# Performance work log

Measured on AMD Instinct MI355X. Metric: run time of the kernel, lower is better.

## Reference

```python
"""Hybrid decoder trunk: 4 interleaved layers (dilated sliding-window attention / HGRN2).

Each layer is one pre-RMSNorm mixer sub-layer with a Mamba-style widened branch:
  h = RMSNorm(x)
  [mixer columns | memory-query columns | gate] = h @ W_in          (one combined projection)
  y = concat(token_mixer(..), memory_cross_attention(..)) * silu(gate)
  x = x + y @ W_out                                                (one output projection)
Layers 0,2 (l mod 2 == 0): LongNet-style dilated causal sliding-window attention,
  head groups (window, dilation) = (128,1), (512,4), (2048,16), keys gathered by stride,
  group outputs merged per head by their softmax denominators.
Layers 1,3 (l mod 2 == 1): HGRN2 gated linear recurrence with state expansion, chunkwise.
Every layer also cross-attends (4 heads) into 256 memory tokens.

Inputs:  x (BATCH, SEQ, D_MODEL) f32, mem (BATCH, 256, D_MODEL) f32, positions (BATCH, SEQ) int32.
Output:  (BATCH, SEQ, D_MODEL).
"""
import math
import jax, jax.numpy as jnp
from jax import lax

D_MODEL = 1024
BATCH = 16
SEQ = 2048
DEPTH = 4

HEAD_DIM = 128
ROT_DIM = HEAD_DIM // 4
ROPE_THETA = 500000.0
DIL_PAIRS = ((128, 1), (512, 4), (2048, 16))
N_GROUPS = len(DIL_PAIRS)
A_HEADS = D_MODEL // HEAD_DIM
A_WIDTH = A_HEADS * HEAD_DIM
A_QKV = N_GROUPS * A_WIDTH
B_HEADS = D_MODEL // HEAD_DIM
B_KEY = 128
B_VAL = 128
B_WIDTH = B_HEADS * B_VAL
CHUNK = 64
MEM_LEN = 256
MEM_HEADS = 4
MEM_WIDTH = MEM_HEADS * HEAD_DIM
MIX_WIDTH = A_WIDTH + MEM_WIDTH
IN_A = 3 * A_QKV + MEM_WIDTH + MIX_WIDTH
IN_B = 3 * B_HEADS * B_KEY + MEM_WIDTH + MIX_WIDTH
N_A_LAYERS = (DEPTH + 1) // 2
N_B_LAYERS = DEPTH // 2
EPS = 1e-6
ATTN_SCALE = 1.0 / math.sqrt(HEAD_DIM)


def rms_norm(x, g):
    xf = x.astype(jnp.float32)
    y = xf * lax.rsqrt(jnp.mean(xf * xf, axis=-1, keepdims=True) + EPS)
    return (y * g.astype(jnp.float32)).astype(x.dtype)


def rotary_tables(positions):
    inv_freq = ROPE_THETA ** (-jnp.arange(0, ROT_DIM, 2, dtype=jnp.float32) / ROT_DIM)
    ang = positions.astype(jnp.float32)[..., None] * inv_freq
    return jnp.cos(ang), jnp.sin(ang)


def apply_partial_rotary(x, cos, sin):
    xf = x.astype(jnp.float32)
    half = ROT_DIM // 2
    x1, x2, rest = xf[..., :half], xf[..., half:ROT_DIM], xf[..., ROT_DIM:]
    out = jnp.concatenate([x1 * cos - x2 * sin, x2 * cos + x1 * sin, rest], axis=-1)
    return out.astype(x.dtype)


def dilated_window_attention(q, k, v, dilation, n_back):
    """Causal dilated sliding window: query t sees t, t-d, ..., t-n_back*d.
    q, k, v: (B, S, H, D). Returns out (B, S, H, D) and log-denominator (B, S, H) f32."""
    B, S, H, Dh = q.shape
    span = dilation * n_back
    Sp = -(-S // span) * span
    nb = Sp // span

    def to_blocks(t):
        t = jnp.pad(t, ((0, 0), (0, Sp - S), (0, 0), (0, 0)))
        return t.reshape(B, nb, n_back, dilation, H, Dh).transpose(0, 3, 1, 2, 4, 5)

    qb, kb, vb = to_blocks(q), to_blocks(k), to_blocks(v)
    shift = lambda t: jnp.pad(t, ((0, 0), (0, 0), (1, 0), (0, 0), (0, 0), (0, 0)))[:, :, :-1]
    kc = jnp.concatenate([shift(kb), kb], axis=3)
    vc = jnp.concatenate([shift(vb), vb], axis=3)
    s = jnp.einsum('brcqhd,brckhd->brchqk', qb, kc).astype(jnp.float32) * ATTN_SCALE
    i = jnp.arange(n_back)[:, None]
    j = jnp.arange(2 * n_back)[None, :]
    dist = n_back + i - j
    band = (dist >= 0) & (dist <= n_back)
    c = jnp.arange(nb)[:, None, None]
    valid = band[None] & ((c * n_back + j[None] - n_back) >= 0)
    valid = valid[None, None, :, None]
    s = jnp.where(valid, s, -jnp.inf)
    m = jnp.max(s, axis=-1, keepdims=True)
    p = jnp.exp(s - m)
    den = jnp.sum(p, axis=-1, keepdims=True)
    o = jnp.einsum('brchqk,brckhd->brcqhd', p.astype(v.dtype), vc).astype(jnp.float32)
    o = o / jnp.moveaxis(den, 3, 4)
    lse = (m + jnp.log(den))[..., 0]
    o = o.transpose(0, 2, 3, 1, 4, 5).reshape(B, Sp, H, Dh)[:, :S]
    lse = lse.transpose(0, 2, 4, 1, 3).reshape(B, Sp, H)[:, :S]
    return o, lse


def dilated_mixer(cols, cos, sin, q_gain, k_gain):
    B, S, _ = cols.shape
    qkv = cols.reshape(B, S, 3, N_GROUPS, A_HEADS, HEAD_DIM)
    q = rms_norm(qkv[:, :, 0], q_gain[:, None, :])
    k = rms_norm(qkv[:, :, 1], k_gain[:, None, :])
    v = qkv[:, :, 2]
    cos5, sin5 = cos[:, :, None, None, :], sin[:, :, None, None, :]
    q = apply_partial_rotary(q, cos5, sin5)
    k = apply_partial_rotary(k, cos5, sin5)
    outs, lses = [], []
    for g, (window, dil) in enumerate(DIL_PAIRS):
        o, lse = dilated_window_attention(q[:, :, g], k[:, :, g], v[:, :, g], dil, window // dil)
        outs.append(o)
        lses.append(lse)
    alpha = jax.nn.softmax(jnp.stack(lses, axis=0), axis=0)
    o = jnp.sum(alpha[..., None] * jnp.stack(outs, axis=0), axis=0)
    return o.reshape(B, S, A_WIDTH).astype(cols.dtype)


def gla_chunk_scan(q, k, v, log_f):
    """S_t = diag(f_t) S_{t-1} + k_t^T v_t ; o_t = q_t S_t. Inputs (B, S, H, d) f32."""
    B, S, H, dk = q.shape
    dv = v.shape[-1]
    nc = S // CHUNK
    to_c = lambda t: t.reshape(B, nc, CHUNK, H, t.shape[-1]).transpose(1, 0, 3, 2, 4)
    qc, kc, vc = to_c(q), to_c(k), to_c(v)
    G = jnp.cumsum(to_c(log_f), axis=3)
    causal = jnp.tril(jnp.ones((CHUNK, CHUNK), dtype=bool))[..., None]

    def step(state, inp):
        qt, kt, vt, Gt = inp
        o_inter = jnp.einsum('bhtk,bhkv->bhtv', qt * jnp.exp(Gt), state)
        diff = Gt[:, :, :, None, :] - Gt[:, :, None, :, :]
        decay = jnp.where(causal, jnp.exp(jnp.where(causal, diff, 0.0)), 0.0)
        attn = jnp.einsum('bhtk,bhsk,bhtsk->bhts', qt, kt, decay)
        o_intra = jnp.einsum('bhts,bhsv->bhtv', attn, vt)
        g_last = Gt[:, :, -1:, :]
        k_dec = kt * jnp.exp(g_last - Gt)
        new_state = jnp.exp(g_last[:, :, 0, :])[..., None] * state + jnp.einsum('bhsk,bhsv->bhkv', k_dec, vt)
        return new_state, o_inter + o_intra

    init = jnp.zeros((B, H, dk, dv), jnp.float32)
    _, o = lax.scan(step, init, (qc, kc, vc, G))
    return o.transpose(1, 0, 3, 2, 4).reshape(B, S, H, dv)


def hgrn2_mixer(cols, lb, o_gain):
    B, S, _ = cols.shape
    w = B_HEADS * B_KEY
    q = cols[..., :w].astype(jnp.float32)
    f = cols[..., w:2 * w].astype(jnp.float32)
    iv = cols[..., 2 * w:].astype(jnp.float32)
    log_f = jnp.logaddexp(jnp.log(lb), jnp.log1p(-lb) + jax.nn.log_sigmoid(f))
    k = (1.0 - lb) * jax.nn.sigmoid(-f)
    sh = lambda t, d: t.reshape(B, S, B_HEADS, d)
    o = gla_chunk_scan(sh(q, B_KEY), sh(k, B_KEY), sh(iv, B_VAL), sh(log_f, B_KEY))
    o = rms_norm(o, o_gain)
    return o.reshape(B, S, B_WIDTH).astype(cols.dtype)


def memory_cross_attention(q_cols, mem, mem_gain, w_kv, q_gain, k_gain):
    B, S, _ = q_cols.shape
    M = mem.shape[1]
    kv = rms_norm(mem, mem_gain) @ w_kv
    km = rms_norm(kv[..., :MEM_WIDTH].reshape(B, M, MEM_HEADS, HEAD_DIM), k_gain)
    vm = kv[..., MEM_WIDTH:].reshape(B, M, MEM_HEADS, HEAD_DIM)
    qm = rms_norm(q_cols.reshape(B, S, MEM_HEADS, HEAD_DIM), q_gain)
    s = jnp.einsum('bshd,bmhd->bhsm', qm, km).astype(jnp.float32) * ATTN_SCALE
    p = jax.nn.softmax(s, axis=-1)
    o = jnp.einsum('bhsm,bmhd->bshd', p.astype(vm.dtype), vm)
    return o.reshape(B, S, MEM_WIDTH)


def setup_inputs(seed: int = 0) -> dict:
    key = jax.random.key(seed)
    ks = jax.random.split(key, 16)
    nrm = lambda k, shape, scale: jax.random.normal(k, shape, jnp.float32) * scale
    gain = lambda k, shape: 1.0 + 0.05 * jax.random.normal(k, shape, jnp.float32)
    x = nrm(ks[0], (BATCH, SEQ, D_MODEL), 1.0)
    mem = nrm(ks[1], (BATCH, MEM_LEN, D_MODEL), 1.0)
    offsets = jax.random.randint(ks[2], (BATCH, 1), 0, 4096, dtype=jnp.int32)
    positions = offsets + jnp.arange(SEQ, dtype=jnp.int32)[None, :]
    return {
        "x": x,
        "mem": mem,
        "positions": positions,
        "norm_gain": gain(ks[3], (DEPTH, D_MODEL)),
        "w_in_a": nrm(ks[4], (N_A_LAYERS, D_MODEL, IN_A), D_MODEL ** -0.5),
        "q_gain_a": gain(ks[5], (N_A_LAYERS, N_GROUPS, HEAD_DIM)),
        "k_gain_a": gain(ks[6], (N_A_LAYERS, N_GROUPS, HEAD_DIM)),
        "w_out_a": nrm(ks[7], (N_A_LAYERS, MIX_WIDTH, D_MODEL), MIX_WIDTH ** -0.5),
        "w_in_b": nrm(ks[8], (N_B_LAYERS, D_MODEL, IN_B), D_MODEL ** -0.5),
        "lb_logits": nrm(ks[9], (DEPTH, B_HEADS * B_KEY), 0.5),
        "o_gain_b": gain(ks[10], (N_B_LAYERS, B_VAL)),
        "w_out_b": nrm(ks[11], (N_B_LAYERS, MIX_WIDTH, D_MODEL), MIX_WIDTH ** -0.5),
        "mem_norm_gain": gain(ks[12], (DEPTH, D_MODEL)),
        "w_mem_kv": nrm(ks[13], (DEPTH, D_MODEL, 2 * MEM_WIDTH), D_MODEL ** -0.5),
        "mem_q_gain": gain(ks[14], (DEPTH, HEAD_DIM)),
        "mem_k_gain": gain(ks[15], (DEPTH, HEAD_DIM)),
    }


def reference(x, mem, positions, norm_gain, w_in_a, q_gain_a, k_gain_a, w_out_a,
              w_in_b, lb_logits, o_gain_b, w_out_b, mem_norm_gain, w_mem_kv,
              mem_q_gain, mem_k_gain):
    cos, sin = rotary_tables(positions)
    sm = jax.nn.softmax(lb_logits.astype(jnp.float32), axis=0)
    lower_bounds = jnp.cumsum(sm, axis=0) - sm[0:1]
    for l in range(DEPTH):
        j = l // 2
        h = rms_norm(x, norm_gain[l])
        if l % 2 == 0:
            cols = h @ w_in_a[j]
            mix = dilated_mixer(cols[..., :3 * A_QKV], cos, sin, q_gain_a[j], k_gain_a[j])
            q_mem = cols[..., 3 * A_QKV:3 * A_QKV + MEM_WIDTH]
            gate = cols[..., 3 * A_QKV + MEM_WIDTH:]
            w_out = w_out_a[j]
        else:
            cols = h @ w_in_b[j]
            wb = 3 * B_HEADS * B_KEY
            mix = hgrn2_mixer(cols[..., :wb], lower_bounds[l], o_gain_b[j])
            q_mem = cols[..., wb:wb + MEM_WIDTH]
            gate = cols[..., wb + MEM_WIDTH:]
            w_out = w_out_b[j]
        mem_out = memory_cross_attention(q_mem, mem, mem_norm_gain[l], w_mem_kv[l],
                                         mem_q_gain[l], mem_k_gain[l])
        y = jnp.concatenate([mix, mem_out], axis=-1) * jax.nn.silu(gate)
        x = x + y @ w_out
    return x
```

## Files before the change

kernel.hip:

```cpp
#include <hip/hip_runtime.h>
#include <hip/hip_cooperative_groups.h>
#include <cstdio>
namespace cg = cooperative_groups;

#define DI __device__ __forceinline__
#define LAS __attribute__((address_space(3)))
typedef unsigned short bf16_t;
typedef short bf16x8 __attribute__((ext_vector_type(8)));
typedef short s16x4 __attribute__((ext_vector_type(4)));
typedef float f32x4 __attribute__((ext_vector_type(4)));
typedef unsigned u32x4 __attribute__((ext_vector_type(4)));
typedef unsigned u32x2 __attribute__((ext_vector_type(2)));

constexpr int T_TOK = 32768, DM = 1024, SEQ = 2048;
constexpr int IN_A = 11264, IN_B = 5120, MIXW = 1536;
constexpr int NTHREADS = 512;
constexpr int LDS_BYTES = 149504;
constexpr int SSQ_LDS_OFF = 131072;
constexpr float EPS = 1e-6f;
constexpr float QSCALE = 0.12751743082459868f;
constexpr float LN2 = 0.6931471805599453f;

constexpr size_t WS_WIN  = 0;
constexpr size_t WS_WOUT = WS_WIN + (size_t)IN_A * DM * 2;
// ... 295 lines not shown
    for (int row0 = (bid * 8 + wave) * 4; row0 < nrows; row0 += nb * 32) {
        f32x4 v[4][4];
#pragma unroll
        for (int r = 0; r < 4; ++r) { const f32x4* src = (const f32x4*)(x + (size_t)(row0 + r) * DM);
#pragma unroll
            for (int i = 0; i < 4; ++i) v[r][i] = src[lane + 64 * i]; }
#pragma unroll
        for (int r = 0; r < 4; ++r) {
            float ss = 0.f;
#pragma unroll
            for (int i = 0; i < 4; ++i) ss += v[r][i][0] * v[r][i][0] + v[r][i][1] * v[r][i][1] + v[r][i][2] * v[r][i][2] + v[r][i][3] * v[r][i][3];
#pragma unroll
            for (int o = 32; o >= 1; o >>= 1) ss += __shfl_xor(ss, o);
            const float rstd = rsqrtf(ss * (1.f / DM) + EPS);
#pragma unroll
            for (int i = 0; i < 4; ++i) { u32x2 w; w.x = pk2(v[r][i][0] * rstd, v[r][i][1] * rstd); w.y = pk2(v[r][i][2] * rstd, v[r][i][3] * rstd);
                *(u32x2*)(xn + (size_t)(row0 + r) * DM + (lane + 64 * i) * 4) = w; }
        }
    }
}

DI void prep_rows(const float* x, bf16_t* xn, float* ssq, int nrows, int bid, int nb) {
    const int tid_ = launder_tid(); const int wave = tid_ >> 6, lane = tid_ & 63;
    for (int row0 = (bid * 8 + wave) * 4; row0 < nrows; row0 += nb * 32) {
        f32x4 v[4][4];
#pragma unroll
        for (int r = 0; r < 4; ++r) { const f32x4* src = (const f32x4*)(x + (size_t)(row0 + r) * DM);
#pragma unroll
            for (int i = 0; i < 4; ++i) v[r][i] = src[lane + 64 * i]; }
#pragma unroll
        for (int r = 0; r < 4; ++r) {
            float ss = 0.f;
#pragma unroll
            for (int i = 0; i < 4; ++i) { u32x2 w; w.x = pk2(v[r][i][0], v[r][i][1]); w.y = pk2(v[r][i][2], v[r][i][3]);
                *(u32x2*)(xn + (size_t)(row0 + r) * DM + (lane + 64 * i) * 4) = w;
                const float b0 = bflo(w.x), b1 = bfhi(w.x), b2 = bflo(w.y), b3 = bfhi(w.y); ss += (b0 * b0 + b1 * b1) + (b2 * b2 + b3 * b3); }
#pragma unroll
            for (int o = 32; o >= 1; o >>= 1) ss += __shfl_xor(ss, o);
            if (lane < 16) ssq[(size_t)(row0 + r) * 16 + lane] = (lane == 0) ? ss : 0.f;
        }
    }
}

constexpr int KVS = 272;
template <int NT, bool DIL>
DI void attn_core(LAS unsigned char* Kl, LAS unsigned char* Vl, const bf16x8 (&qf)[4], int k0, int qi, bool noprev, int flip, f32x4 (&o)[8], float& m_out, float& l_out) {
    const int lane = launder_tid() & 63, l15 = lane & 15, quad = lane >> 4;
    f32x4 s[NT];
#pragma unroll
    for (int kt = 0; kt < NT; ++kt) {
        s[kt] = (f32x4){0.f, 0.f, 0.f, 0.f};
        LAS unsigned char* kp = Kl + ((k0 + 16 * kt + l15) ^ flip) * KVS + quad * 16;
#pragma unroll
        for (int ks = 0; ks < 4; ++ks) { const bf16x8 kf = *(const LAS bf16x8*)(kp + ks * 64); s[kt] = mfma16(kf, qf[ks], s[kt]); }
    }
    float m = -INFINITY;
#pragma unroll
    for (int kt = 0; kt < NT; ++kt)
#pragma unroll
        for (int r = 0; r < 4; ++r) {
            if (DIL) {
                const int j = k0 + 16 * kt + 4 * quad + r; bool valid = true;
                if (kt == 0) valid = valid && (j >= qi);
                if (kt == NT - 1) valid = valid && (j <= qi + 128);
                if (noprev) valid = valid && (j >= 128);
                if (kt == 0 || kt == NT - 1 || noprev) s[kt][r] = valid ? s[kt][r] : -INFINITY; }
            m = fmaxf(m, s[kt][r]);
        }
    m = fmaxf(m, __shfl_xor(m, 16)); m = fmaxf(m, __shfl_xor(m, 32));
    float l = 0.f;
#pragma unroll
    for (int kt = 0; kt < NT; ++kt)
#pragma unroll
        for (int r = 0; r < 4; ++r) { const float p = __builtin_amdgcn_exp2f(s[kt][r] - m); l += p; s[kt][r] = p; }
    l += __shfl_xor(l, 16); l += __shfl_xor(l, 32);
#pragma unroll
    for (int dt = 0; dt < 8; ++dt) o[dt] = (f32x4){0.f, 0.f, 0.f, 0.f};
    constexpr int NP = (NT + 1) / 2;
#pragma unroll
    for (int pp = 0; pp < NP; ++pp) {
        u32x4 pw; pw.x = pk2(s[2 * pp][0], s[2 * pp][1]); pw.y = pk2(s[2 * pp][2], s[2 * pp][3]);
        if (2 * pp + 1 < NT) { pw.z = pk2(s[(2 * pp + 1 < NT) ? 2 * pp + 1 : 0][0], s[(2 * pp + 1 < NT) ? 2 * pp + 1 : 0][1]); pw.w = pk2(s[(2 * pp + 1 < NT) ? 2 * pp + 1 : 0][2], s[(2 * pp + 1 < NT) ? 2 * pp + 1 : 0][3]); }
        else { pw.z = 0u; pw.w = 0u; }
        const bf16x8 pf = __builtin_bit_cast(bf16x8, pw);
        LAS unsigned char* vlo = Vl + ((k0 + 32 * pp + 4 * quad + (l15 >> 2)) ^ flip) * KVS + (l15 & 3) * 8;
        LAS unsigned char* vhi = (2 * pp + 1 < NT) ? Vl + ((k0 + 32 * pp + 16 + 4 * quad + (l15 >> 2)) ^ flip) * KVS + (l15 & 3) * 8 : vlo;
#pragma unroll
        for (int dt = 0; dt < 8; ++dt) {
            const s16x4 lo = __builtin_amdgcn_ds_read_tr16_b64_v4i16((LAS s16x4*)(vlo + dt * 32));
            const s16x4 hi = __builtin_amdgcn_ds_read_tr16_b64_v4i16((LAS s16x4*)(vhi + dt * 32));
            const bf16x8 vf = __builtin_shufflevector(lo, hi, 0, 1, 2, 3, 4, 5, 6, 7);
            o[dt] = mfma16(vf, pf, o[dt]);
        }
    }
    m_out = m; l_out = l;
}

DI void rot_cs(int pos, double f2pi, float& cs, float& sn) {
    const double rev = (double)pos * f2pi; const float fr = (float)(rev - __builtin_floor(rev));
    cs = __builtin_amdgcn_cosf(fr); sn = __builtin_amdgcn_sinf(fr);
}
#define ROTF(i) ((i) == 0 ? 0.15915494309189535 : (i) == 1 ? 0.0700865215877985 : (i) == 2 ? 0.03086376340470123 : (i) == 3 ? 0.013591370636193905 : \
                 (i) == 4 ? 0.005985185712713705 : (i) == 5 ? 0.002635675898667414 : (i) == 6 ? 0.001160663641240061 : (i) == 7 ? 0.0005111175045375439 : \
                 (i) == 8 ? 0.00022507907903927653 : (i) == 9 ? 9.911730936901935e-05 : (i) == 10 ? 4.364795279280289e-05 : (i) == 11 ? 1.9221100684944863e-05 : \
                 (i) == 12 ? 8.464330808241401e-06 : (i) == 13 ? 3.727408601915352e-06 : (i) == 14 ? 1.6414262627950345e-06 : 7.228293068832865e-07)

__device__ const double kRotF[16] = {0.15915494309189535, 0.0700865215877985, 0.03086376340470123, 0.013591370636193905, 0.005985185712713705, 0.002635675898667414, 0.001160663641240061, 0.0005111175045375439,
                                     0.00022507907903927653, 9.911730936901935e-05, 4.364795279280289e-05, 1.9221100684944863e-05, 8.464330808241401e-06, 3.727408601915352e-06, 1.6414262627950345e-06, 7.228293068832865e-07};
DI void dil_chain(LAS unsigned char* lds, bf16_t* cols, float* lse, const float* rot, const float* qgain, const float* kgain, int w, int grp) {
    const int tid = launder_tid(), lane = tid & 63, wave = tid >> 6, l15 = lane & 15, quad = lane >> 4;
    int g, bl, h, r, c0, nblk;
    if (w < 256)      { g = 0; bl = w >> 5; h = (w >> 2) & 7; r = 0; c0 = (w & 3) * 4; nblk = 4; }
    else if (w < 512) { const int q = w - 256; g = 1; bl = q >> 5; h = (q >> 2) & 7; r = q & 3; c0 = 0; nblk = 4; }
    else              { const int q = w - 512; g = 2; bl = q >> 7; h = (q >> 4) & 7; r = q & 15; c0 = 0; nblk = 1; }
    const int d = 1 << (2 * g);
    const int bglob = grp * 8 + bl;
    const int qoff = g * 1024 + h * 128, koff = 3072 + qoff, voff = 6144 + qoff;
    LAS unsigned char* Kl = lds; LAS unsigned char* Vl = lds + 256 * KVS;
    const GAS float* qg = launder_g(qgain + g * 128); const GAS float* kg = launder_g(kgain + g * 128); const GAS float* rotg = launder_g(rot);
    const bf16_t* bbase = cols + (size_t)bl * SEQ * IN_A;
    const int srow = tid >> 2, sq = tid & 3;
    const int i0 = wave * 16, qi = i0 + l15;
    u32x4 kr[4], vr[4], qr[4];
#define DIL_LOAD(cc) do { const int p_ = ((cc) * 128 + srow) * d + r; const bf16_t* rp_ = bbase + (size_t)p_ * IN_A; \
        _Pragma("unroll") for (int e_ = 0; e_ < 4; ++e_) { kr[e_] = *(const u32x4*)(rp_ + koff + sq * 32 + e_ * 8); vr[e_] = *(const u32x4*)(rp_ + voff + sq * 32 + e_ * 8); } } while (0)
#define DIL_LOADQ(cc) do { const int p_ = ((cc) * 128 + qi) * d + r; const bf16_t* rp_ = bbase + (size_t)p_ * IN_A + qoff; \
        _Pragma("unroll") for (int ks_ = 0; ks_ < 4; ++ks_) qr[ks_] = *(const u32x4*)(rp_ + ks_ * 32 + quad * 8); } while (0)
#define DIL_STAGE(cc) do { const int row_ = ((cc) & 1) * 128 + srow; LAS unsigned char* dK_ = Kl + row_ * KVS + sq * 64; LAS unsigned char* dV_ = Vl + row_ * KVS + sq * 64; \
        _Pragma("unroll") for (int e_ = 0; e_ < 4; ++e_) *(LAS u32x4*)(dV_ + e_ * 16) = vr[e_]; \
        float kf_[32]; float ss_ = 0.f; \
        _Pragma("unroll") for (int e_ = 0; e_ < 4; ++e_) _Pragma("unroll") for (int w_ = 0; w_ < 4; ++w_) { kf_[e_ * 8 + 2 * w_] = bflo(kr[e_][w_]); kf_[e_ * 8 + 2 * w_ + 1] = bfhi(kr[e_][w_]); } \
        _Pragma("unroll") for (int e_ = 0; e_ < 32; ++e_) ss_ += kf_[e_] * kf_[e_]; \
        ss_ += __shfl_xor(ss_, 1); ss_ += __shfl_xor(ss_, 2); \
        const float rstd_ = rsqrtf(ss_ * (1.f / 128.f) + EPS); \
        const GAS f32x4* gp_ = (const GAS f32x4*)(kg + sq * 32); \
        _Pragma("unroll") for (int e_ = 0; e_ < 8; ++e_) { const f32x4 gv_ = gp_[e_]; kf_[4 * e_] *= rstd_ * gv_[0]; kf_[4 * e_ + 1] *= rstd_ * gv_[1]; kf_[4 * e_ + 2] *= rstd_ * gv_[2]; kf_[4 * e_ + 3] *= rstd_ * gv_[3]; } \
        if (sq == 0) { const GAS f32x4* rt_ = (const GAS f32x4*)(rotg + (size_t)(bglob * SEQ + ((cc) * 128 + srow) * d + r) * 32); \
            _Pragma("unroll") for (int q4_ = 0; q4_ < 4; ++q4_) { const f32x4 cs4_ = rt_[q4_], sn4_ = rt_[4 + q4_]; \
                _Pragma("unroll") for (int u_ = 0; u_ < 4; ++u_) { const int q_ = 4 * q4_ + u_; const float x1_ = kf_[q_], x2_ = kf_[16 + q_]; kf_[q_] = x1_ * cs4_[u_] - x2_ * sn4_[u_]; kf_[16 + q_] = x2_ * cs4_[u_] + x1_ * sn4_[u_]; } } } \
        _Pragma("unroll") for (int e_ = 0; e_ < 4; ++e_) { u32x4 w_; w_.x = pk2(kf_[8 * e_], kf_[8 * e_ + 1]); w_.y = pk2(kf_[8 * e_ + 2], kf_[8 * e_ + 3]); w_.z = pk2(kf_[8 * e_ + 4], kf_[8 * e_ + 5]); w_.w = pk2(kf_[8 * e_ + 6], kf_[8 * e_ + 7]); \
            *(LAS u32x4*)(dK_ + e_ * 16) = w_; } } while (0)
    __syncthreads();
    if (c0 > 0) { DIL_LOAD(c0 - 1); DIL_STAGE(c0 - 1); }
    else { const int row_ = 128 + srow; const u32x4 z = (u32x4){0u, 0u, 0u, 0u};
#pragma unroll
        for (int e = 0; e < 4; ++e) { *(LAS u32x4*)(Kl + row_ * KVS + sq * 64 + e * 16) = z; *(LAS u32x4*)(Vl + row_ * KVS + sq * 64 + e * 16) = z; } }
    DIL_LOAD(c0); DIL_LOADQ(c0);
    for (int c = c0; c < c0 + nblk; ++c) {
        if (c > c0) __syncthreads();
        DIL_STAGE(c);
        const int p = (c * 128 + qi) * d + r;
        bf16_t* qrow = cols + (size_t)(bl * SEQ + p) * IN_A + qoff;
        bf16x8 qf[4];
        {
            float qv[4][8]; float ss = 0.f;
#pragma unroll
            for (int ks = 0; ks < 4; ++ks) { const u32x4 wq = qr[ks];
                qv[ks][0] = bflo(wq.x); qv[ks][1] = bfhi(wq.x); qv[ks][2] = bflo(wq.y); qv[ks][3] = bfhi(wq.y); qv[ks][4] = bflo(wq.z); qv[ks][5] = bfhi(wq.z); qv[ks][6] = bflo(wq.w); qv[ks][7] = bfhi(wq.w); }
#pragma unroll
            for (int ks = 0; ks < 4; ++ks)
#pragma unroll
                for (int e = 0; e < 8; ++e) ss += qv[ks][e] * qv[ks][e];
            ss += __shfl_xor(ss, 16); ss += __shfl_xor(ss, 32);
            const float rstd = rsqrtf(ss * (1.f / 128.f) + EPS) * QSCALE;
#pragma unroll
            for (int ks = 0; ks < 4; ++ks) { const f32x4 g0 = *(const GAS f32x4*)(qg + ks * 32 + quad * 8), g1 = *(const GAS f32x4*)(qg + ks * 32 + quad * 8 + 4);
                qv[ks][0] *= rstd * g0[0]; qv[ks][1] *= rstd * g0[1]; qv[ks][2] *= rstd * g0[2]; qv[ks][3] *= rstd * g0[3];
                qv[ks][4] *= rstd * g1[0]; qv[ks][5] *= rstd * g1[1]; qv[ks][6] *= rstd * g1[2]; qv[ks][7] *= rstd * g1[3]; }
            const GAS float* rt = rotg + (size_t)(bglob * SEQ + p) * 32 + (quad & 1) * 8;
            const f32x4 c0 = *(const GAS f32x4*)rt, c1 = *(const GAS f32x4*)(rt + 4), s0 = *(const GAS f32x4*)(rt + 16), s1 = *(const GAS f32x4*)(rt + 20);
            const bool second = quad >= 2;
#pragma unroll
            for (int e = 0; e < 8; ++e) {
                const float cs = e < 4 ? c0[e & 3] : c1[e & 3], sn = e < 4 ? s0[e & 3] : s1[e & 3];
                const float mine = qv[0][e], other = __shfl_xor(mine, 32);
                qv[0][e] = second ? (mine * cs + other * sn) : (mine * cs - other * sn);
            }
#pragma unroll
            for (int ks = 0; ks < 4; ++ks) { u32x4 wq; wq.x = pk2(qv[ks][0], qv[ks][1]); wq.y = pk2(qv[ks][2], qv[ks][3]); wq.z = pk2(qv[ks][4], qv[ks][5]); wq.w = pk2(qv[ks][6], qv[ks][7]); qf[ks] = __builtin_bit_cast(bf16x8, wq); }
        }
        if (c + 1 < c0 + nblk) { DIL_LOAD(c + 1); DIL_LOADQ(c + 1); }
        __syncthreads();
        f32x4 o[8]; float m, l;
        attn_core<9, true>(Kl, Vl, qf, i0, qi, c == 0, (c & 1) ? 0 : 128, o, m, l);
        const float inv = 1.f / l;
#pragma unroll
        for (int dt = 0; dt < 8; dt += 2) {
            u32x2 w0, w1; w0.x = pk2(o[dt][0] * inv, o[dt][1] * inv); w0.y = pk2(o[dt][2] * inv, o[dt][3] * inv); w1.x = pk2(o[dt + 1][0] * inv, o[dt + 1][1] * inv); w1.y = pk2(o[dt + 1][2] * inv, o[dt + 1][3] * inv);
            *(u32x4*)(qrow + (dt + (quad & 1)) * 16 + (quad >> 1) * 8) = swap16_pack(w0, w1); }
        if (quad == 0) lse[(size_t)(bl * SEQ + p) * 24 + g * 8 + h] = (m + __log2f(l)) * LN2;
    }
#undef DIL_LOAD
#undef DIL_LOADQ
#undef DIL_STAGE
}

DI void mem_attn_unit(LAS unsigned char* lds, bf16_t* cols, int ldc, int qmoff, int gmoff, const bf16_t* kvm, int lay, const float* qgain, const float* kgain, int unit, int bbase, int nq) {
    const int tid = launder_tid(), lane = tid & 63, wave = tid >> 6, l15 = lane & 15, quad = lane >> 4;
    const int nsub = 16 / nq, qsub = unit % nsub, bh = unit / nsub, h = bh & 3, bl = bh >> 2;
    const GAS float* qgg = launder_g(qgain); const GAS float* kgg = launder_g(kgain); const GAS bf16_t* kvmg = launder_g(kvm);
    const int bglob = bbase + bl;
    LAS unsigned char* Kl = lds; LAS unsigned char* Vl = lds + 256 * KVS;
    __syncthreads();
    {
        const int j = tid >> 1, half = tid & 1;
        LAS unsigned char* dK = Kl + j * KVS + half * 128; LAS unsigned char* dV = Vl + j * KVS + half * 128;
        const GAS bf16_t* rowp = kvmg + (size_t)(bglob * 256 + j) * 4096 + lay * 1024 + h * 128 + half * 64;
        const GAS u32x4* ks = (const GAS u32x4*)rowp; const GAS u32x4* vs = (const GAS u32x4*)(rowp + 512);
        u32x4 kr[8], vr[8];
#pragma unroll
        for (int e = 0; e < 8; ++e) { kr[e] = ks[e]; vr[e] = vs[e]; }
#pragma unroll
        for (int e = 0; e < 8; ++e) *(LAS u32x4*)(dV + e * 16) = vr[e];
        float ss = 0.f;
#pragma unroll
        for (int e = 0; e < 8; ++e)
#pragma unroll
            for (int w = 0; w < 4; ++w) { const float a = bflo(kr[e][w]), b = bfhi(kr[e][w]); ss += a * a + b * b; }
        ss += __shfl_xor(ss, 1);
        const float rstd = rsqrtf(ss * (1.f / 128.f) + EPS);
        const GAS f32x4* gp = (const GAS f32x4*)(kgg + half * 64);
#pragma unroll
        for (int e = 0; e < 8; ++e) {
            const f32x4 g0 = gp[2 * e], g1 = gp[2 * e + 1];
            u32x4 w;
            w.x = pk2(bflo(kr[e].x) * rstd * g0[0], bfhi(kr[e].x) * rstd * g0[1]); w.y = pk2(bflo(kr[e].y) * rstd * g0[2], bfhi(kr[e].y) * rstd * g0[3]);
            w.z = pk2(bflo(kr[e].z) * rstd * g1[0], bfhi(kr[e].z) * rstd * g1[1]); w.w = pk2(bflo(kr[e].w) * rstd * g1[2], bfhi(kr[e].w) * rstd * g1[3]);
            *(LAS u32x4*)(dK + e * 16) = w;
        }
    }
    u32x4 qr[4];
#define MEM_LOADQ(qt_) do { const bf16_t* qp_ = cols + (size_t)(bl * SEQ + (qt_) * 128 + wave * 16 + l15) * ldc + qmoff + h * 128; \
        _Pragma("unroll") for (int ks_ = 0; ks_ < 4; ++ks_) qr[ks_] = *(const u32x4*)(qp_ + ks_ * 32 + quad * 8); } while (0)
    MEM_LOADQ(qsub * nq);
    __syncthreads();
    for (int qq = 0; qq < nq; ++qq) {
        const int qt = qsub * nq + qq;
        const int p = qt * 128 + wave * 16 + l15;
        bf16_t* rowp = cols + (size_t)(bl * SEQ + p) * ldc;
        bf16x8 qf[4];
        {
            float qv[4][8]; float ss = 0.f;
#pragma unroll
            for (int ks = 0; ks < 4; ++ks) { const u32x4 w = qr[ks];
                qv[ks][0] = bflo(w.x); qv[ks][1] = bfhi(w.x); qv[ks][2] = bflo(w.y); qv[ks][3] = bfhi(w.y); qv[ks][4] = bflo(w.z); qv[ks][5] = bfhi(w.z); qv[ks][6] = bflo(w.w); qv[ks][7] = bfhi(w.w); }
#pragma unroll
            for (int ks = 0; ks < 4; ++ks)
#pragma unroll
                for (int e = 0; e < 8; ++e) ss += qv[ks][e] * qv[ks][e];
            ss += __shfl_xor(ss, 16); ss += __shfl_xor(ss, 32);
            const float rstd = rsqrtf(ss * (1.f / 128.f) + EPS) * QSCALE;
#pragma unroll
            for (int ks = 0; ks < 4; ++ks) { const f32x4 g0 = *(const GAS f32x4*)(qgg + ks * 32 + quad * 8), g1 = *(const GAS f32x4*)(qgg + ks * 32 + quad * 8 + 4);
                u32x4 w; w.x = pk2(qv[ks][0] * rstd * g0[0], qv[ks][1] * rstd * g0[1]); w.y = pk2(qv[ks][2] * rstd * g0[2], qv[ks][3] * rstd * g0[3]);
                w.z = pk2(qv[ks][4] * rstd * g1[0], qv[ks][5] * rstd * g1[1]); w.w = pk2(qv[ks][6] * rstd * g1[2], qv[ks][7] * rstd * g1[3]); qf[ks] = __builtin_bit_cast(bf16x8, w); }
        }
        if (qq + 1 < nq) MEM_LOADQ(qt + 1);
        bf16_t* grow = rowp + gmoff + h * 128;
        u32x4 gwv[4];
#pragma unroll
        for (int dp = 0; dp < 4; ++dp) gwv[dp] = *(const u32x4*)(grow + (2 * dp + (quad & 1)) * 16 + (quad >> 1) * 8);
        f32x4 o[8]; float m, l;
        attn_core<16, false>(Kl, Vl, qf, 0, 0, false, 0, o, m, l);
        const float inv = 1.f / l;
#pragma unroll
        for (int dp = 0; dp < 4; ++dp) {
            const int dt = 2 * dp;
            u32x2 w0, w1; w0.x = pk2(o[dt][0] * inv, o[dt][1] * inv); w0.y = pk2(o[dt][2] * inv, o[dt][3] * inv); w1.x = pk2(o[dt + 1][0] * inv, o[dt + 1][1] * inv); w1.y = pk2(o[dt + 1][2] * inv, o[dt + 1][3] * inv);
            const u32x4 ov = swap16_pack(w0, w1), gw = gwv[dp];
            u32x4 y;
#pragma unroll
            for (int e = 0; e < 4; ++e) y[e] = pk2(bflo(ov[e]) * silu(bflo(gw[e])), bfhi(ov[e]) * silu(bfhi(gw[e])));
            *(u32x4*)(grow + (dt + (quad & 1)) * 16 + (quad >> 1) * 8) = y;
        }
    }
#undef MEM_LOADQ
}

DI void gla_item(LAS unsigned char* lds, bf16_t* cols, const float* lb, int item) {
    const int tid = launder_tid(), lane = tid & 63, wave = tid >> 6, l15 = lane & 15, quad = lane >> 4;
    const int vh = item & 1, h = (item >> 1) & 7, b = item >> 4;
    LAS unsigned char* RQ = lds; LAS unsigned char* RF = RQ + 16384; LAS unsigned char* QT = RF + 16384; LAS unsigned char* KT = QT + 17408; LAS unsigned char* QG = KT + 17408;
    LAS unsigned char* KD = QG + 17408; LAS unsigned char* VT = KD + 18432; LAS unsigned char* AT = VT + 9216; LAS unsigned char* ST = AT + 9216; LAS unsigned char* GL = ST + 17408; LAS unsigned char* SEG = GL + 512;
    bf16_t* base = cols + (size_t)b * SEQ * IN_B;
    const int qcol = h * 128, fcol = 1024 + h * 128, vcol = 2048 + h * 128 + vh * 64;
    const int ek = tid & 127, eseg = tid >> 7;
    const GAS float* lbg = launder_g(lb);
    const float lbk = lbg[h * 128 + ek], omlb = 1.f - lbk;
    f32x4 sacc[4];
#pragma unroll
    for (int i = 0; i < 4; ++i) sacc[i] = (f32x4){0.f, 0.f, 0.f, 0.f};
    __syncthreads();
    for (int i = tid; i < 17408 / 16; i += NTHREADS) ((LAS u32x4*)ST)[i] = (u32x4){0u, 0u, 0u, 0u};
    const int lrow = tid >> 3, lc16 = tid & 7, vt_t = tid & 63, vt_v8 = tid >> 6;
    u32x4 pq0, pq1, pf0, pf1, pv;
#define GLA_LOAD(cc) do { const bf16_t* rp = base + (size_t)((cc) * 64 + lrow) * IN_B; \
        pq0 = *(const u32x4*)(rp + qcol + lc16 * 8); pq1 = *(const u32x4*)(rp + qcol + 64 + lc16 * 8); \
        pf0 = *(const u32x4*)(rp + fcol + lc16 * 8); pf1 = *(const u32x4*)(rp + fcol + 64 + lc16 * 8); \
        pv = *(const u32x4*)(base + (size_t)((cc) * 64 + vt_t) * IN_B + vcol + vt_v8 * 8); } while (0)
#define GLA_STORE() do { *(LAS u32x4*)(RQ + lrow * 256 + lc16 * 16) = pq0; *(LAS u32x4*)(RQ + lrow * 256 + 128 + lc16 * 16) = pq1; \
        *(LAS u32x4*)(RF + lrow * 256 + lc16 * 16) = pf0; *(LAS u32x4*)(RF + lrow * 256 + 128 + lc16 * 16) = pf1; \
        LAS bf16_t* vt = (LAS bf16_t*)VT + (vt_v8 * 8) * 72 + vt_t; \
        vt[0 * 72] = (bf16_t)(pv.x & 0xffffu); vt[1 * 72] = (bf16_t)(pv.x >> 16); vt[2 * 72] = (bf16_t)(pv.y & 0xffffu); vt[3 * 72] = (bf16_t)(pv.y >> 16); \
        vt[4 * 72] = (bf16_t)(pv.z & 0xffffu); vt[5 * 72] = (bf16_t)(pv.z >> 16); vt[6 * 72] = (bf16_t)(pv.w & 0xffffu); vt[7 * 72] = (bf16_t)(pv.w >> 16); } while (0)
    GLA_LOAD(0); GLA_STORE();
    for (int c = 0; c < 32; ++c) {
        __syncthreads();
        if (c + 1 < 32) GLA_LOAD(c + 1);
        float cp[16], kk[16], qq[16]; float run = 1.f;
#pragma unroll
        for (int tt = 0; tt < 16; ++tt) { const int t = eseg * 16 + tt;
            const float z = bf2f(((LAS bf16_t*)RF)[t * 128 + ek]);
            const float sg = __builtin_amdgcn_rcpf(1.f + __expf(-z)); const float fg = lbk + omlb * sg;
            run *= fg; cp[tt] = run; kk[tt] = 1.f - fg; qq[tt] = bf2f(((LAS bf16_t*)RQ)[t * 128 + ek]); }
        ((LAS float*)SEG)[eseg * 128 + ek] = run;
        __syncthreads();
        const float s0 = ((LAS float*)SEG)[ek], s1 = ((LAS float*)SEG)[128 + ek], s2 = ((LAS float*)SEG)[256 + ek], s3 = ((LAS float*)SEG)[384 + ek];
        const float pmid = s0 * s1, ptail = s2 * s3;
        const float e1s = (eseg == 0) ? __builtin_amdgcn_rcpf(s0) * __builtin_amdgcn_rcpf(s1) : (eseg == 1) ? __builtin_amdgcn_rcpf(s1) : (eseg == 2) ? 1.f : s2;
        if (eseg == 0) ((LAS float*)GL)[ek] = pmid * ptail;
        unsigned kdp[8];
#pragma unroll
        for (int tt = 0; tt < 16; tt += 2) {
            float kd2[2];
#pragma unroll
            for (int u = 0; u < 2; ++u) { const int t = eseg * 16 + tt + u;
                const float e1 = cp[tt + u] * e1s, r1 = __builtin_amdgcn_rcpf(e1);
                ((LAS bf16_t*)QG)[t * 136 + ek] = f2bf(qq[tt + u] * e1 * pmid);
                ((LAS bf16_t*)QT)[t * 136 + ek] = f2bf(qq[tt + u] * e1);
                ((LAS bf16_t*)KT)[t * 136 + ek] = f2bf(kk[tt + u] * r1);
                kd2[u] = kk[tt + u] * (ptail * r1); }
            kdp[tt >> 1] = pk2(kd2[0], kd2[1]);
        }
        *(LAS u32x4*)(KD + ek * 144 + eseg * 32) = (u32x4){kdp[0], kdp[1], kdp[2], kdp[3]};
        *(LAS u32x4*)(KD + ek * 144 + eseg * 32 + 16) = (u32x4){kdp[4], kdp[5], kdp[6], kdp[7]};
        __syncthreads();
        const int tt_ = wave >> 1;
        {
            bf16x8 bq[4];
#pragma unroll
            for (int ks = 0; ks < 4; ++ks) bq[ks] = *(const LAS bf16x8*)(QT + (16 * tt_ + l15) * 272 + ks * 64 + quad * 16);
#pragma unroll
            for (int u = 0; u < 2; ++u) { const int st = 2 * (wave & 1) + u;
                f32x4 a = (f32x4){0.f, 0.f, 0.f, 0.f};
                if (st <= tt_) {
#pragma unroll
                    for (int ks = 0; ks < 4; ++ks) { const bf16x8 ka = *(const LAS bf16x8*)(KT + (16 * st + l15) * 272 + ks * 64 + quad * 16); a = mfma16(ka, bq[ks], a); }
                }
                const int tq = 16 * tt_ + l15, sb = 16 * st + 4 * quad;
                const float a0 = (st <= tt_ && sb + 0 <= tq) ? a[0] : 0.f, a1 = (st <= tt_ && sb + 1 <= tq) ? a[1] : 0.f, a2 = (st <= tt_ && sb + 2 <= tq) ? a[2] : 0.f, a3 = (st <= tt_ && sb + 3 <= tq) ? a[3] : 0.f;
                u32x2 w; w.x = pk2(a0, a1); w.y = pk2(a2, a3);
                *(LAS u32x2*)(AT + tq * 144 + sb * 2) = w; }
        }
        __syncthreads();
        {
            bf16x8 bq[4], ba[2];
#pragma unroll
            for (int ks = 0; ks < 4; ++ks) bq[ks] = *(const LAS bf16x8*)(QG + (16 * tt_ + l15) * 272 + ks * 64 + quad * 16);
#pragma unroll
            for (int ks = 0; ks < 2; ++ks) ba[ks] = *(const LAS bf16x8*)(AT + (16 * tt_ + l15) * 144 + ks * 64 + quad * 16);
            u32x2 wv[2];
#pragma unroll
            for (int u = 0; u < 2; ++u) { const int vt = 2 * (wave & 1) + u;
                f32x4 a = (f32x4){0.f, 0.f, 0.f, 0.f};
#pragma unroll
                for (int ks = 0; ks < 4; ++ks) { const bf16x8 sa = *(const LAS bf16x8*)(ST + (16 * vt + l15) * 272 + ks * 64 + quad * 16); a = mfma16(sa, bq[ks], a); }
#pragma unroll
                for (int ks = 0; ks < 2; ++ks) { const bf16x8 va = *(const LAS bf16x8*)(VT + (16 * vt + l15) * 144 + ks * 64 + quad * 16); a = mfma16(va, ba[ks], a); }
                wv[u].x = pk2(a[0], a[1]); wv[u].y = pk2(a[2], a[3]); }
            *(u32x4*)(base + (size_t)(c * 64 + 16 * tt_ + l15) * IN_B + vcol + 16 * (2 * (wave & 1) + (quad & 1)) + 8 * (quad >> 1)) = swap16_pack(wv[0], wv[1]);
        }
        {
            bf16x8 ka[2];
#pragma unroll
            for (int ks = 0; ks < 2; ++ks) ka[ks] = *(const LAS bf16x8*)(KD + (16 * wave + l15) * 144 + ks * 64 + quad * 16);
            const f32x4 gl = *(const LAS f32x4*)(GL + (16 * wave + 4 * quad) * 4);
#pragma unroll
            for (int vt = 0; vt < 4; ++vt) { sacc[vt] = sacc[vt] * gl;
#pragma unroll
                for (int ks = 0; ks < 2; ++ks) { const bf16x8 vb = *(const LAS bf16x8*)(VT + (16 * vt + l15) * 144 + ks * 64 + quad * 16); sacc[vt] = mfma16(ka[ks], vb, sacc[vt]); } }
        }
        __syncthreads();
#pragma unroll
        for (int vt = 0; vt < 4; ++vt) { u32x2 w; w.x = pk2(sacc[vt][0], sacc[vt][1]); w.y = pk2(sacc[vt][2], sacc[vt][3]);
            *(LAS u32x2*)(ST + (16 * vt + l15) * 272 + (16 * wave + 4 * quad) * 2) = w; }
        if (c + 1 < 32) GLA_STORE();
    }
#undef GLA_LOAD
#undef GLA_STORE
}

DI void gate_A(bf16_t* cols, const float* lse, int ntok, int bid, int nb) {
    const int tid = launder_tid(), sub = tid & 127, h = sub >> 4, d8 = (sub & 15) * 8;
    constexpr int U = 4;
    for (int tok0 = bid * 4 + (tid >> 7); tok0 < ntok; tok0 += nb * 4 * U) {
        u32x4 o0[U], o1[U], o2[U], gt[U]; float l0[U], l1[U], l2[U];
#pragma unroll
        for (int u = 0; u < U; ++u) { const int tok = min(tok0 + u * nb * 4, ntok - 1); const bf16_t* rowp = cols + (size_t)tok * IN_A;
            l0[u] = lse[(size_t)tok * 24 + h]; l1[u] = lse[(size_t)tok * 24 + 8 + h]; l2[u] = lse[(size_t)tok * 24 + 16 + h];
            o0[u] = *(const u32x4*)(rowp + h * 128 + d8); o1[u] = *(const u32x4*)(rowp + 1024 + h * 128 + d8); o2[u] = *(const u32x4*)(rowp + 2048 + h * 128 + d8);
            gt[u] = *(const u32x4*)(rowp + 9728 + h * 128 + d8); }
#pragma unroll
        for (int u = 0; u < U; ++u) { const int tok = tok0 + u * nb * 4; if (tok >= ntok) continue;
            const float m = fmaxf(l0[u], fmaxf(l1[u], l2[u]));
            float w0 = __expf(l0[u] - m), w1 = __expf(l1[u] - m), w2 = __expf(l2[u] - m);
            const float inv = 1.f / (w0 + w1 + w2); w0 *= inv; w1 *= inv; w2 *= inv;
            u32x4 y;
#pragma unroll
            for (int e = 0; e < 4; ++e) {
                const float ylo = (w0 * bflo(o0[u][e]) + w1 * bflo(o1[u][e]) + w2 * bflo(o2[u][e])) * silu(bflo(gt[u][e]));
                const float yhi = (w0 * bfhi(o0[u][e]) + w1 * bfhi(o1[u][e]) + w2 * bfhi(o2[u][e])) * silu(bfhi(gt[u][e]));
                y[e] = pk2(ylo, yhi); }
            *(u32x4*)(cols + (size_t)tok * IN_A + 9728 + h * 128 + d8) = y; }
    }
}
DI void gate_B(bf16_t* cols, const float* ogain, int ntok, int bid, int nb) {
    const int tid = launder_tid(), sub = tid & 127, h = sub >> 4, d8 = (sub & 15) * 8;
    const GAS float* ogg = launder_g(ogain);
    const f32x4 g0 = *(const GAS f32x4*)(ogg + d8), g1 = *(const GAS f32x4*)(ogg + d8 + 4);
    constexpr int U = 4;
    for (int tok0 = bid * 4 + (tid >> 7); tok0 < ntok; tok0 += nb * 4 * U) {
        u32x4 ow[U], gt[U];
#pragma unroll
        for (int u = 0; u < U; ++u) { const bf16_t* rowp = cols + (size_t)(tok0 + u * nb * 4) * IN_B;
            ow[u] = *(const u32x4*)(rowp + 2048 + h * 128 + d8); gt[u] = *(const u32x4*)(rowp + 3584 + h * 128 + d8); }
#pragma unroll
        for (int u = 0; u < U; ++u) {
            float ov[8]; float ss = 0.f;
#pragma unroll
            for (int e = 0; e < 4; ++e) { ov[2 * e] = bflo(ow[u][e]); ov[2 * e + 1] = bfhi(ow[u][e]); }
#pragma unroll
            for (int e = 0; e < 8; ++e) ss += ov[e] * ov[e];
            ss += __shfl_xor(ss, 1); ss += __shfl_xor(ss, 2); ss += __shfl_xor(ss, 4); ss += __shfl_xor(ss, 8);
            const float rstd = rsqrtf(ss * (1.f / 128.f) + EPS);
            u32x4 y;
            y[0] = pk2(ov[0] * rstd * g0[0] * silu(bflo(gt[u][0])), ov[1] * rstd * g0[1] * silu(bfhi(gt[u][0])));
            y[1] = pk2(ov[2] * rstd * g0[2] * silu(bflo(gt[u][1])), ov[3] * rstd * g0[3] * silu(bfhi(gt[u][1])));
            y[2] = pk2(ov[4] * rstd * g1[0] * silu(bflo(gt[u][2])), ov[5] * rstd * g1[1] * silu(bfhi(gt[u][2])));
            y[3] = pk2(ov[6] * rstd * g1[2] * silu(bflo(gt[u][3])), ov[7] * rstd * g1[3] * silu(bfhi(gt[u][3])));
            *(u32x4*)(cols + (size_t)(tok0 + u * nb * 4) * IN_B + 3584 + h * 128 + d8) = y; }
    }
}

constexpr int NSTEPS = 26;
__device__ const unsigned char kSteps[NSTEPS][4] = {
    {0, 0, 0, 0}, {1, 0, 0, 0},
    {2, 0, 0, 0}, {3, 0, 0, 0}, {4, 0, 0, 0}, {5, 0, 0, 0}, {2, 0, 1, 0}, {3, 0, 1, 0}, {4, 0, 1, 1}, {5, 0, 1, 0},
    {2, 1, 0, 0}, {3, 1, 0, 0}, {4, 1, 0, 1}, {5, 1, 0, 0},
    {2, 2, 0, 0}, {3, 2, 0, 0}, {4, 2, 0, 0}, {5, 2, 0, 0}, {2, 2, 1, 0}, {3, 2, 1, 0}, {4, 2, 1, 1}, {5, 2, 1, 0},
    {2, 3, 0, 0}, {3, 3, 0, 0}, {4, 3, 0, 0}, {5, 3, 0, 0}};

__global__ void __launch_bounds__(NTHREADS, 2) fwd_megakernel(Params P) {
    extern __shared__ __attribute__((aligned(16))) unsigned char lds_raw[];
    LAS unsigned char* lds = (LAS unsigned char*)lds_raw;
    cg::grid_group grid = cg::this_grid();
    const int bid = blockIdx.x, nb = gridDim.x, tid = threadIdx.x;
    unsigned char* ws = P.ws;
    const float* x_in = P.in[0]; const float* mem = P.in[1]; const int* positions = (const int*)P.in[2];
    const float* norm_gain = P.in[3]; const float* w_in_a = P.in[4]; const float* q_gain_a = P.in[5]; const float* k_gain_a = P.in[6]; const float* w_out_a = P.in[7];
    const float* w_in_b = P.in[8]; const float* lb_logits = P.in[9]; const float* o_gain_b = P.in[10]; const float* w_out_b = P.in[11];
    const float* mem_norm_gain = P.in[12]; const float* w_mem_kv = P.in[13]; const float* mem_q_gain = P.in[14]; const float* mem_k_gain = P.in[15];
    bf16_t* WinT = (bf16_t*)(ws + WS_WIN); bf16_t* WoutT = (bf16_t*)(ws + WS_WOUT); bf16_t* XN = (bf16_t*)(ws + WS_XN); bf16_t* KVM = (bf16_t*)(ws + WS_KVM);
    bf16_t* MEMN = (bf16_t*)(ws + WS_MEMN); bf16_t* WkvT = (bf16_t*)(ws + WS_WKV); float* LSE = (float*)(ws + WS_LSE); float* LB = (float*)(ws + WS_LB); bf16_t* COLS = (bf16_t*)(ws + WS_COLS);
    float* ROT = (float*)(ws + WS_ROT);
    float* SSQ = (float*)(ws + WS_SSQ); bf16_t* WoutT2 = (bf16_t*)(ws + WS_WOUT2);
    float* out = P.out;
    volatile LAS unsigned* bst = (volatile LAS unsigned*)(lds + LDS_BYTES - 16);
    if (tid < 4) bst[tid] = 0u;
    __syncthreads();
    const XcdBarrier xbar = xcd_barrier_post((unsigned*)(ws + WS_BAR), bst);

    for (int step = 0; step < NSTEPS; ++step) {
        const int op = kSteps[step][0], l = kSteps[step][1], grp = kSteps[step][2];
        const int j = l >> 1; const bool isA = (l & 1) == 0;
        if (op == 0) {
            convert_wT(lds, w_in_a, norm_gain, WinT, DM, IN_A, bid, nb);
            convert_wT(lds, w_out_a, nullptr, WoutT, MIXW, DM, bid, nb);
            prep_rows(x_in, XN, SSQ, T_TOK, bid, nb);
            for (int q = 0; q < 4; ++q) convert_wT(lds, w_mem_kv + (size_t)q * DM * 1024, mem_norm_gain + q * DM, WkvT + (size_t)q * 1024 * DM, DM, 1024, bid, nb);
            norm_rows(mem, MEMN, 4096, bid, nb);
            {
                for (int e = bid * NTHREADS + launder_tid(); e < T_TOK * 16; e += nb * NTHREADS) {
                    const int tok = e >> 4, i = e & 15; float cs, sn; rot_cs(positions[tok], kRotF[i], cs, sn);
                    ROT[(size_t)tok * 32 + i] = cs; ROT[(size_t)tok * 32 + 16 + i] = sn; }
                for (int c = bid * NTHREADS + launder_tid(); c < 1024; c += nb * NTHREADS) {
                    const float a0 = lb_logits[c], a1 = lb_logits[1024 + c], a2 = lb_logits[2048 + c], a3 = lb_logits[3072 + c];
                    const float m = fmaxf(fmaxf(a0, a1), fmaxf(a2, a3));
                    const float e0 = __expf(a0 - m), e1 = __expf(a1 - m), e2 = __expf(a2 - m), e3 = __expf(a3 - m), inv = 1.f / (e0 + e1 + e2 + e3);
                    LB[c] = e1 * inv; LB[1024 + c] = (e1 + e2 + e3) * inv;
                }
            }
        } else if (op == 1 || op == 2 || op == 5) {
            pg8::Gemm g; pg8::Epi E; E.O = nullptr; E.ldc = 0; E.ssq_in = nullptr; E.X = nullptr; E.C = nullptr; E.ssq_out = nullptr;
            if (op == 1)      { g.A = MEMN; g.Bt = WkvT; g.M = 4096; g.N = 4096; g.K = DM; g.lda = DM; E.mode = 0; E.O = KVM; E.ldc = 4096; }
            else if (op == 2) { const int ldc = isA ? IN_A : IN_B; g.A = XN + (size_t)grp * 16384 * DM; g.Bt = WinT; g.M = isA ? 16384 : T_TOK; g.N = ldc; g.K = DM; g.lda = DM; E.mode = 0; E.O = COLS; E.ldc = ldc;
                                E.ssq_in = SSQ + (size_t)grp * 16384 * 16; }
            else              { const int ldc = isA ? IN_A : IN_B; g.A = COLS + (isA ? 9728 : 3584); g.Bt = (l & 1) ? WoutT2 : WoutT; g.M = isA ? 16384 : T_TOK; g.N = DM; g.K = MIXW; g.lda = ldc; E.mode = 1;
                                E.X = XN + (size_t)grp * 16384 * DM;
                                if (l == 3) E.C = out + (size_t)grp * 16384 * DM; else E.ssq_out = SSQ + (size_t)grp * 16384 * 16; }
            pg8::StaticOrder S; S.init(g.M, g.N, nb, bid);
            pg8::gemm_phase(lds, g, S, E);
        } else if (op == 3) {
            if (isA) { for (int it = bid; it < 1536; it += nb) dil_chain(lds, COLS, LSE, ROT, q_gain_a + j * 384, k_gain_a + j * 384, it, grp); }
            else     { for (int it = bid; it < 256; it += nb) gla_item(lds, COLS, LB + j * 1024, it); }
            const int ldc = isA ? IN_A : IN_B, qmoff = isA ? 9216 : 3072, gmoff = isA ? (9728 + 1024) : (3584 + 1024), nq = isA ? 2 : 4;
            for (int it = bid; it < 256; it += nb) mem_attn_unit(lds, COLS, ldc, qmoff, gmoff, KVM, l, mem_q_gain + l * 128, mem_k_gain + l * 128, it, grp * 8, nq);
        } else {
            if (isA) gate_A(COLS, LSE, 16384, bid, nb); else gate_B(COLS, o_gain_b + j * 128, T_TOK, bid, nb);
            if (kSteps[step][3]) {
                const int l1 = l + 1, j1 = l1 >> 1; const bool a1 = (l1 & 1) == 0;
                const float* win = a1 ? w_in_a + (size_t)j1 * DM * IN_A : w_in_b + (size_t)j1 * DM * IN_B;
                const float* wout = a1 ? w_out_a + (size_t)j1 * MIXW * DM : w_out_b + (size_t)j1 * MIXW * DM;
                convert_wT(lds, win, norm_gain + l1 * DM, WinT, DM, a1 ? IN_A : IN_B, bid, nb);
                convert_wT(lds, wout, nullptr, (l1 & 1) ? WoutT2 : WoutT, MIXW, DM, bid, nb);
            }
        }
        if (op == 1) continue;
        if (nb > (1 << 20)) grid.sync();
        xcd_barrier(xbar);
    }
}

extern "C" void kernel_launch(void* const* d_in, const int* in_sizes, int n_in, void* d_out, int out_size, void* d_ws, size_t ws_size, hipStream_t stream) {
// ... 22 lines not shown
```

Before: 4.043 ms.

## Stagger query prep across wave halves in dilated attention; store HGRN2 output unswizzled

In the dilated attention loop, waves 0-3 now do query normalization/rotary and issue the next block's prefetch before the barrier, while waves 4-7 do the same work after the barrier. The aim is to overlap their preprocessing and loads with the other half's attention compute instead of having all waves stall together. In the HGRN2 output path, the swizzled 16-byte pack store is replaced by two plain 8-byte stores per lane. This drops the lane shuffle but issues more, narrower global writes. The wave split also adds divergence across the barrier and duplicated code, so prefetch issue timing changes for each half.

```diff
diff --git a/kernel.hip b/kernel.hip
--- a/kernel.hip
+++ b/kernel.hip
@@ -471,6 +471,8 @@
         const int p = (c * 128 + qi) * d + r;
         bf16_t* qrow = cols + (size_t)(bl * SEQ + p) * IN_A + qoff;
         bf16x8 qf[4];
+        const bool lead = wave < 4;
+        if (lead) {
         {
             float qv[4][8]; float ss = 0.f;
 #pragma unroll
@@ -498,8 +500,39 @@
 #pragma unroll
             for (int ks = 0; ks < 4; ++ks) { u32x4 wq; wq.x = pk2(qv[ks][0], qv[ks][1]); wq.y = pk2(qv[ks][2], qv[ks][3]); wq.z = pk2(qv[ks][4], qv[ks][5]); wq.w = pk2(qv[ks][6], qv[ks][7]); qf[ks] = __builtin_bit_cast(bf16x8, wq); }
         }
-        if (c + 1 < c0 + nblk) { DIL_LOAD(c + 1); DIL_LOADQ(c + 1); }
+            if (c + 1 < c0 + nblk) { DIL_LOAD(c + 1); DIL_LOADQ(c + 1); }
+        }
         __syncthreads();
+        if (!lead) {
+        {
+            float qv[4][8]; float ss = 0.f;
+#pragma unroll
+            for (int ks = 0; ks < 4; ++ks) { const u32x4 wq = qr[ks];
+                qv[ks][0] = bflo(wq.x); qv[ks][1] = bfhi(wq.x); qv[ks][2] = bflo(wq.y); qv[ks][3] = bfhi(wq.y); qv[ks][4] = bflo(wq.z); qv[ks][5] = bfhi(wq.z); qv[ks][6] = bflo(wq.w); qv[ks][7] = bfhi(wq.w); }
+#pragma unroll
+            for (int ks = 0; ks < 4; ++ks)
+#pragma unroll
+                for (int e = 0; e < 8; ++e) ss += qv[ks][e] * qv[ks][e];
+            ss += __shfl_xor(ss, 16); ss += __shfl_xor(ss, 32);
+            const float rstd = rsqrtf(ss * (1.f / 128.f) + EPS) * QSCALE;
+#pragma unroll
+            for (int ks = 0; ks < 4; ++ks) { const f32x4 g0 = *(const GAS f32x4*)(qg + ks * 32 + quad * 8), g1 = *(const GAS f32x4*)(qg + ks * 32 + quad * 8 + 4);
+                qv[ks][0] *= rstd * g0[0]; qv[ks][1] *= rstd * g0[1]; qv[ks][2] *= rstd * g0[2]; qv[ks][3] *= rstd * g0[3];
+                qv[ks][4] *= rstd * g1[0]; qv[ks][5] *= rstd * g1[1]; qv[ks][6] *= rstd * g1[2]; qv[ks][7] *= rstd * g1[3]; }
+            const GAS float* rt = rotg + (size_t)(bglob * SEQ + p) * 32 + (quad & 1) * 8;
+            const f32x4 c0 = *(const GAS f32x4*)rt, c1 = *(const GAS f32x4*)(rt + 4), s0 = *(const GAS f32x4*)(rt + 16), s1 = *(const GAS f32x4*)(rt + 20);
+            const bool second = quad >= 2;
+#pragma unroll
+            for (int e = 0; e < 8; ++e) {
+                const float cs = e < 4 ? c0[e & 3] : c1[e & 3], sn = e < 4 ? s0[e & 3] : s1[e & 3];
+                const float mine = qv[0][e], other = __shfl_xor(mine, 32);
+                qv[0][e] = second ? (mine * cs + other * sn) : (mine * cs - other * sn);
+            }
+#pragma unroll
+            for (int ks = 0; ks < 4; ++ks) { u32x4 wq; wq.x = pk2(qv[ks][0], qv[ks][1]); wq.y = pk2(qv[ks][2], qv[ks][3]); wq.z = pk2(qv[ks][4], qv[ks][5]); wq.w = pk2(qv[ks][6], qv[ks][7]); qf[ks] = __builtin_bit_cast(bf16x8, wq); }
+        }
+            if (c + 1 < c0 + nblk) { DIL_LOAD(c + 1); DIL_LOADQ(c + 1); }
+        }
         f32x4 o[8]; float m, l;
         attn_core<9, true>(Kl, Vl, qf, i0, qi, c == 0, (c & 1) ? 0 : 128, o, m, l);
         const float inv = 1.f / l;
@@ -678,7 +711,6 @@
             for (int ks = 0; ks < 4; ++ks) bq[ks] = *(const LAS bf16x8*)(QG + (16 * tt_ + l15) * 272 + ks * 64 + quad * 16);
 #pragma unroll
             for (int ks = 0; ks < 2; ++ks) ba[ks] = *(const LAS bf16x8*)(AT + (16 * tt_ + l15) * 144 + ks * 64 + quad * 16);
-            u32x2 wv[2];
 #pragma unroll
             for (int u = 0; u < 2; ++u) { const int vt = 2 * (wave & 1) + u;
                 f32x4 a = (f32x4){0.f, 0.f, 0.f, 0.f};
@@ -686,8 +718,8 @@
                 for (int ks = 0; ks < 4; ++ks) { const bf16x8 sa = *(const LAS bf16x8*)(ST + (16 * vt + l15) * 272 + ks * 64 + quad * 16); a = mfma16(sa, bq[ks], a); }
 #pragma unroll
                 for (int ks = 0; ks < 2; ++ks) { const bf16x8 va = *(const LAS bf16x8*)(VT + (16 * vt + l15) * 144 + ks * 64 + quad * 16); a = mfma16(va, ba[ks], a); }
-                wv[u].x = pk2(a[0], a[1]); wv[u].y = pk2(a[2], a[3]); }
-            *(u32x4*)(base + (size_t)(c * 64 + 16 * tt_ + l15) * IN_B + vcol + 16 * (2 * (wave & 1) + (quad & 1)) + 8 * (quad >> 1)) = swap16_pack(wv[0], wv[1]);
+                u32x2 w; w.x = pk2(a[0], a[1]); w.y = pk2(a[2], a[3]);
+                *(u32x2*)(base + (size_t)(c * 64 + 16 * tt_ + l15) * IN_B + vcol + 16 * vt + 4 * quad) = w; }
         }
         {
             bf16x8 ka[2];
```

New measurement: 4.027 ms. Within noise of the previous version (-0.4%).
